# Kernel tuning notes

Measured on AMD Instinct MI355X. Metric: run time of the kernel, lower is better.

## Reference

```python
"""Hybrid bidirectional encoder trunk (DEPTH layers) applied to two request groups with the same weights.

Inputs:
  x_prompt   (BATCH, SEQ, D_MODEL)          x_sample   (DEC_BATCH, DEC_SEQ, D_MODEL)
  mem_prompt (BATCH, N_MEM, D_MODEL)        mem_sample (DEC_BATCH, N_MEM, D_MODEL)
  plus the shared parameter arrays.
Outputs: (y_prompt (BATCH, SEQ, D_MODEL), y_sample (DEC_BATCH, DEC_SEQ, D_MODEL)).

Even layers: [short gated conv | sliding-window GQA with sink | memory cross-attn] head groups.
Odd layers:  [axial-rotary GQA | differential attention | memory cross-attn] head groups.
Each layer: pre-RMSNorm -> one combined input projection (branch inputs + SiLU gate path)
-> branches -> concat -> * silu(gate) -> one output projection -> residual add.
"""
import math
import jax, jax.numpy as jnp
from jax import lax
import numpy as np

D_MODEL = 1024
BATCH = 8
SEQ = 8192
DEPTH = 4
DEC_BATCH = 8
DEC_SEQ = 4096

HEAD_DIM = 64
CONV_WIDTH = D_MODEL // 2
CONV_K = 3
SWA_HEADS = D_MODEL // 128
SWA_KV_HEADS = SWA_HEADS // 4
WINDOW = 128
AX_HEADS = D_MODEL // 128
AX_KV_HEADS = AX_HEADS // 4
DIFF_HEADS = D_MODEL // 256
MEM_HEADS = 4
N_MEM = 256
GRID_W = 64
Q_BLOCK = 128
ROPE_THETA = 10000.0
EPS = 1e-6
NEG = -1e30

SWA_Q = SWA_HEADS * HEAD_DIM
SWA_KV = SWA_KV_HEADS * HEAD_DIM
AX_Q = AX_HEADS * HEAD_DIM
AX_KV = AX_KV_HEADS * HEAD_DIM
DIFF_QK = 2 * DIFF_HEADS * HEAD_DIM
DIFF_V = DIFF_HEADS * 2 * HEAD_DIM
MEM_WIDTH = MEM_HEADS * HEAD_DIM
MIX_WIDTH = CONV_WIDTH + SWA_Q + MEM_WIDTH
EVEN_SPLITS = (CONV_WIDTH, CONV_WIDTH, CONV_WIDTH, SWA_Q, SWA_KV, SWA_KV, MEM_WIDTH, MIX_WIDTH)
ODD_SPLITS = (AX_Q, AX_KV, AX_KV, DIFF_QK, DIFF_QK, DIFF_V, MEM_WIDTH, MIX_WIDTH)
IN_WIDTH = sum(EVEN_SPLITS)
N_EVEN = (DEPTH + 1) // 2
N_ODD = DEPTH // 2


def rms_norm(x, g):
    xf = x.astype(jnp.float32)
    y = xf * lax.rsqrt(jnp.mean(xf * xf, axis=-1, keepdims=True) + EPS)
    return (y * g.astype(jnp.float32)).astype(x.dtype)


def heads(t, n):
    return t.reshape(t.shape[:-1] + (n, t.shape[-1] // n))


def split_cols(u, sizes):
    idx = [int(i) for i in np.cumsum(sizes)[:-1]]
    return jnp.split(u, idx, axis=-1)


def rope_angles(pos, dim):
    inv = ROPE_THETA ** (-jnp.arange(0, dim, 2, dtype=jnp.float32) / dim)
    return pos.astype(jnp.float32)[:, None] * inv[None, :]


def apply_rope(x, ang):
    cos = jnp.cos(ang)[None, :, None, :].astype(x.dtype)
    sin = jnp.sin(ang)[None, :, None, :].astype(x.dtype)
    x1, x2 = jnp.split(x, 2, axis=-1)
    return jnp.concatenate([x1 * cos - x2 * sin, x2 * cos + x1 * sin], axis=-1)


def axial_rope(x, row_ang, col_ang):
    half = HEAD_DIM // 2
    return jnp.concatenate([apply_rope(x[..., :half], row_ang),
                            apply_rope(x[..., half:], col_ang)], axis=-1)


def sweep_query_blocks(fn, q):
    b, s = q.shape[:2]
    nb = s // Q_BLOCK
    qb = jnp.moveaxis(q.reshape((b, nb, Q_BLOCK) + q.shape[2:]), 1, 0)
    out = jnp.moveaxis(lax.map(fn, qb), 0, 1)
    return out.reshape((b, s) + out.shape[3:])


def short_conv(gb, gc, hc, w):
    inner = gc * hc
    p = jnp.pad(inner, ((0, 0), (1, 1), (0, 0)))
    conv = p[:, :-2] * w[0] + p[:, 1:-1] * w[1] + p[:, 2:] * w[2]
    return gb * conv


def window_attention(q, k, v, sink):
    b, s, h, d = q.shape
    hkv = k.shape[2]
    g = h // hkv
    nb = s // WINDOW
    qb = q.reshape(b, nb, WINDOW, hkv, g, d)

    def band(t):
        tp = jnp.pad(t.reshape(b, nb, WINDOW, hkv, d), ((0, 0), (1, 1), (0, 0), (0, 0), (0, 0)))
        return jnp.concatenate([tp[:, :-2], tp[:, 1:-1], tp[:, 2:]], axis=2)

    kb, vb = band(k), band(v)
    sc = jnp.einsum('bnqkgd,bnjkd->bnkgqj', qb, kb, preferred_element_type=jnp.float32) * (d ** -0.5)
    blk = jnp.arange(nb)[:, None, None]
    qpos = blk * WINDOW + jnp.arange(WINDOW)[None, :, None]
    kpos = (blk - 1) * WINDOW + jnp.arange(3 * WINDOW)[None, None, :]
    mask = (jnp.abs(qpos - kpos) <= WINDOW) & (kpos >= 0) & (kpos < s)
    sc = jnp.where(mask[None, :, None, None], sc, NEG)
    sink_l = jnp.broadcast_to(sink.astype(jnp.float32).reshape(1, 1, hkv, g, 1, 1), sc.shape[:-1] + (1,))
    p = jax.nn.softmax(jnp.concatenate([sc, sink_l], axis=-1), axis=-1)[..., :-1]
    o = jnp.einsum('bnkgqj,bnjkd->bnqkgd', p.astype(v.dtype), vb)
    return o.reshape(b, s, h * d)


def dense_gqa(q, k, v):
    b, s, h, d = q.shape
    hkv = k.shape[2]
    g = h // hkv
    scale = d ** -0.5

    def block(qi):
        sc = jnp.einsum('bqkgd,bskd->bkgqs', qi, k, preferred_element_type=jnp.float32) * scale
        p = jax.nn.softmax(sc, axis=-1).astype(v.dtype)
        return jnp.einsum('bkgqs,bskd->bqkgd', p, v)

    o = sweep_query_blocks(block, q.reshape(b, s, hkv, g, d))
    return o.reshape(b, s, h * d)


def diff_attention(q, k, v, lam_vec, subln_g, layer):
    b, s, h2, d = q.shape
    h = h2 // 2
    lambda_init = 0.8 - 0.6 * math.exp(-0.3 * layer)
    lv = lam_vec.astype(jnp.float32)
    lam = jnp.exp(jnp.sum(lv[0] * lv[1])) - jnp.exp(jnp.sum(lv[2] * lv[3])) + lambda_init
    scale = d ** -0.5

    def block(qi):
        sc = jnp.einsum('bqhd,bshd->bhqs', qi, k, preferred_element_type=jnp.float32) * scale
        p = jax.nn.softmax(sc, axis=-1).reshape(b, h, 2, qi.shape[1], s)
        a = p[:, :, 0] - lam * p[:, :, 1]
        return jnp.einsum('bhqs,bshe->bqhe', a.astype(v.dtype), v)

    o = sweep_query_blocks(block, q)
    o = rms_norm(o, subln_g) * (1.0 - lambda_init)
    return o.reshape(b, s, h * 2 * d)


def memory_attention(q, mk, mv):
    b, s, hm, d = q.shape
    sc = jnp.einsum('bqhd,bmhd->bhqm', q, mk, preferred_element_type=jnp.float32) * (d ** -0.5)
    p = jax.nn.softmax(sc, axis=-1).astype(mv.dtype)
    return jnp.einsum('bhqm,bmhd->bqhd', p, mv).reshape(b, s, hm * d)


def trunk(x, mem, norm_g, w_in, w_out, mem_norm_g, w_mem_kv, mem_qk_g, conv_w, swa_qk_g,
          swa_sink, ax_qk_g, diff_qk_g, diff_lambda, diff_subln_g):
    b, s, _ = x.shape
    rows = s // GRID_W
    ang_1d = rope_angles(jnp.arange(s), HEAD_DIM)
    row_ang = rope_angles(jnp.repeat(jnp.arange(rows), GRID_W), HEAD_DIM // 2)
    col_ang = rope_angles(jnp.tile(jnp.arange(GRID_W), rows), HEAD_DIM // 2)
    for l in range(DEPTH):
        h = rms_norm(x, norm_g[l])
        u = h @ w_in[l]
        mkv = rms_norm(mem, mem_norm_g[l]) @ w_mem_kv[l]
        mk, mv = jnp.split(mkv, 2, axis=-1)
        mk = rms_norm(heads(mk, MEM_HEADS), mem_qk_g[l, 1])
        mv = heads(mv, MEM_HEADS)
        if l % 2 == 0:
            e = l // 2
            gb, gc, hc, q, k, v, mq, z = split_cols(u, EVEN_SPLITS)
            y1 = short_conv(gb, gc, hc, conv_w[e])
            q = apply_rope(rms_norm(heads(q, SWA_HEADS), swa_qk_g[e, 0]), ang_1d)
            k = apply_rope(rms_norm(heads(k, SWA_KV_HEADS), swa_qk_g[e, 1]), ang_1d)
            y2 = window_attention(q, k, heads(v, SWA_KV_HEADS), swa_sink[e])
        else:
            o = l // 2
            q, k, v, dq, dk, dv, mq, z = split_cols(u, ODD_SPLITS)
            q = axial_rope(rms_norm(heads(q, AX_HEADS), ax_qk_g[o, 0]), row_ang, col_ang)
            k = axial_rope(rms_norm(heads(k, AX_KV_HEADS), ax_qk_g[o, 1]), row_ang, col_ang)
            y1 = dense_gqa(q, k, heads(v, AX_KV_HEADS))
            dq = apply_rope(rms_norm(heads(dq, 2 * DIFF_HEADS), diff_qk_g[o, 0]), ang_1d)
            dk = apply_rope(rms_norm(heads(dk, 2 * DIFF_HEADS), diff_qk_g[o, 1]), ang_1d)
            y2 = diff_attention(dq, dk, heads(dv, DIFF_HEADS), diff_lambda[o], diff_subln_g[o], l)
        mq = rms_norm(heads(mq, MEM_HEADS), mem_qk_g[l, 0])
        ym = memory_attention(mq, mk, mv)
        y = jnp.concatenate([y1, y2, ym], axis=-1)
        x = x + (y * jax.nn.silu(z)) @ w_out[l]
    return x


def setup_inputs(seed: int = 0) -> dict:
    key = jax.random.key(seed)
    ks = jax.random.split(key, 18)
    f32 = jnp.float32
    nrm = lambda k, shp, sc: jax.random.normal(k, shp, f32) * sc
    gain = lambda k, shp: 1.0 + 0.02 * jax.random.normal(k, shp, f32)
    return {
        'x_prompt': nrm(ks[0], (BATCH, SEQ, D_MODEL), 1.0),
        'x_sample': nrm(ks[1], (DEC_BATCH, DEC_SEQ, D_MODEL), 1.0),
        'mem_prompt': nrm(ks[2], (BATCH, N_MEM, D_MODEL), 1.0),
        'mem_sample': nrm(ks[3], (DEC_BATCH, N_MEM, D_MODEL), 1.0),
        'norm_g': gain(ks[4], (DEPTH, D_MODEL)),
        'w_in': nrm(ks[5], (DEPTH, D_MODEL, IN_WIDTH), D_MODEL ** -0.5),
        'w_out': nrm(ks[6], (DEPTH, MIX_WIDTH, D_MODEL), MIX_WIDTH ** -0.5),
        'mem_norm_g': gain(ks[7], (DEPTH, D_MODEL)),
        'w_mem_kv': nrm(ks[8], (DEPTH, D_MODEL, 2 * MEM_WIDTH), D_MODEL ** -0.5),
        'mem_qk_g': gain(ks[9], (DEPTH, 2, HEAD_DIM)),
        'conv_w': nrm(ks[10], (N_EVEN, CONV_K, CONV_WIDTH), CONV_K ** -0.5),
        'swa_qk_g': gain(ks[11], (N_EVEN, 2, HEAD_DIM)),
        'swa_sink': nrm(ks[12], (N_EVEN, SWA_HEADS), 0.5),
        'ax_qk_g': gain(ks[13], (N_ODD, 2, HEAD_DIM)),
        'diff_qk_g': gain(ks[14], (N_ODD, 2, HEAD_DIM)),
        'diff_lambda': nrm(ks[15], (N_ODD, 4, HEAD_DIM), 0.1),
        'diff_subln_g': gain(ks[16], (N_ODD, 2 * HEAD_DIM)),
    }


def reference(x_prompt, x_sample, mem_prompt, mem_sample, norm_g, w_in, w_out, mem_norm_g,
              w_mem_kv, mem_qk_g, conv_w, swa_qk_g, swa_sink, ax_qk_g, diff_qk_g,
              diff_lambda, diff_subln_g):
    y_prompt = trunk(x_prompt, mem_prompt, norm_g, w_in, w_out, mem_norm_g, w_mem_kv, mem_qk_g,
                     conv_w, swa_qk_g, swa_sink, ax_qk_g, diff_qk_g, diff_lambda, diff_subln_g)
    y_sample = trunk(x_sample, mem_sample, norm_g, w_in, w_out, mem_norm_g, w_mem_kv, mem_qk_g,
                     conv_w, swa_qk_g, swa_sink, ax_qk_g, diff_qk_g, diff_lambda, diff_subln_g)
    return (y_prompt, y_sample)
```

## Files before the change

### kernel.hip

```cpp
#include <hip/hip_runtime.h>
#include <hip/hip_cooperative_groups.h>
#include <cstdint>
#include <cstdio>
namespace cg = cooperative_groups;

#ifndef MULTI_LAUNCH
#define MULTI_LAUNCH 0
#endif

#ifndef PROBE_ODD
#define PROBE_ODD 0
#endif
#ifndef PROBE_EVEN
#define PROBE_EVEN 0
#endif
#ifndef PROBE_GIN
#define PROBE_GIN 0
#endif
#define DI __device__ __forceinline__
#define LAS __attribute__((address_space(3)))
typedef unsigned short bf16_t;
typedef short bf16x8 __attribute__((ext_vector_type(8)));
typedef short s16x4 __attribute__((ext_vector_type(4)));
typedef float f32x16 __attribute__((ext_vector_type(16)));
typedef float f32x4 __attribute__((ext_vector_type(4)));
typedef unsigned u32x4 __attribute__((ext_vector_type(4)));
typedef unsigned u32x2 __attribute__((ext_vector_type(2)));

constexpr int NTOK = 98304, NTOKP = 65536, UW = 3840, DM = 1024, MIXW = 1280;
constexpr int NTHREADS = 512;
constexpr int AT = 256;
constexpr int LDS_BYTES = 131072 + 32768;
constexpr float EPSF = 1e-6f;
constexpr float LOG2E = 1.4426950408889634f;
constexpr int NPHASE = 13;

struct Params {
  const float *xp, *xs, *memp, *mems, *norm_g, *w_in, *w_out, *mem_norm_g, *w_mem_kv, *mem_qk_g, *conv_w, *swa_qk_g,
      *swa_sink, *ax_qk_g, *diff_qk_g, *diff_lambda, *diff_subln_g;
  float* out;
  bf16_t *u, *xb, *wt_in, *wt_out, *wt_mem, *memb, *memkv;
  float *rstd, *rstd_mem, *tab1c, *tab1s, *tabac, *tabas, *lam;
  int phase_lo, phase_hi, probe, pad_;
};

typedef __bf16 bf16x2_t __attribute__((ext_vector_type(2)));
typedef float f32x2 __attribute__((ext_vector_type(2)));
DI unsigned cvtpk(float lo, float hi) { f32x2 v = {lo, hi}; bf16x2_t b = __builtin_convertvector(v, bf16x2_t); return __builtin_bit_cast(unsigned, b); }
DI float bf2f(unsigned short b) { return __uint_as_float(((unsigned)b) << 16); }
DI float bflo(unsigned w) { return __uint_as_float(w << 16); }
DI float bfhi(unsigned w) { return __uint_as_float(w & 0xffff0000u); }
DI int ltid() { int t; asm volatile("v_mov_b32 %0, %1" : "=v"(t) : "v"(threadIdx.x)); return t; }
DI int crow(int i, int h) { return (i & 3) + 8 * (i >> 2) + 4 * h; }
DI float swapmax(float v) { auto rr = __builtin_amdgcn_permlane32_swap(__float_as_uint(v), __float_as_uint(v), false, false); return fmaxf(__uint_as_float(rr[0]), __uint_as_float(rr[1])); }
DI float swapsum(float v) { auto rr = __builtin_amdgcn_permlane32_swap(__float_as_uint(v), __float_as_uint(v), false, false); return __uint_as_float(rr[0]) + __uint_as_float(rr[1]); }
DI float shx(float v, int lane, int o) { return __int_as_float(__builtin_amdgcn_ds_bpermute(((lane ^ o) & 63) << 2, __float_as_int(v))); }
DI float silu(float z) { return z / (1.f + __expf(-z)); }
#define MFMA32(a, b, c) __builtin_amdgcn_mfma_f32_32x32x16_bf16((a), (b), (c), 0, 0, 0)

DI void tok_info(int t, int& S, int& seq0, int& pos, int& sq) {
  if (t < NTOKP) { S = 8192; seq0 = t & ~8191; pos = t & 8191; sq = t >> 13; }
  else { int tt = t - NTOKP; S = 4096; seq0 = NTOKP + (tt & ~4095); pos = tt & 4095; sq = 8 + (tt >> 12); }
}

DI void transpose_tile(char* lds, const float* src, const float* g, bf16_t* dst, int K, int N, int k0, int n0) {
  float* tile = (float*)lds;
  const int tid = ltid(), a = tid >> 6, b = tid & 63;
#pragma unroll 4
  for (int i = 0; i < 8; ++i) { int kk = i * 8 + a; float v = src[(size_t)(k0 + kk) * N + n0 + b]; if (g) v *= g[k0 + kk]; tile[kk * 65 + b] = v; }
  __syncthreads();
#pragma unroll 4
  for (int i = 0; i < 8; ++i) { int nn = i * 8 + a; float v = tile[b * 65 + nn]; dst[(size_t)(n0 + nn) * K + k0 + b] = (bf16_t)(cvtpk(v, v) & 0xffffu); }
  __syncthreads();
}

DI void norm_rows(const float* src, bf16_t* dst, float* ssq, int row_begin, int row_end, int gw, int nw) {
  const int lane = ltid() & 63;
  for (int row = row_begin + gw; row < row_end; row += nw) {
    const float* s = src + (size_t)(row - row_begin) * DM; bf16_t* d = dst + (size_t)row * DM;
    f32x4 v[4]; float ss = 0.f;
#pragma unroll
    for (int j = 0; j < 4; ++j) { v[j] = *(const f32x4*)(s + (lane + 64 * j) * 4); ss += v[j][0] * v[j][0] + v[j][1] * v[j][1] + v[j][2] * v[j][2] + v[j][3] * v[j][3]; }
#pragma unroll
    for (int o = 32; o > 0; o >>= 1) ss += shx(ss, lane, o);
    const float rs = ssq ? 1.f : rsqrtf(ss * (1.f / DM) + EPSF);
#pragma unroll
    for (int j = 0; j < 4; ++j) { u32x2 w; w.x = cvtpk(v[j][0] * rs, v[j][1] * rs); w.y = cvtpk(v[j][2] * rs, v[j][3] * rs); *(u32x2*)(d + (lane + 64 * j) * 4) = w; }
    if (ssq && lane == 0) ssq[row] = ss;
  }
}

DI void phase_prep(char* lds, const Params& p) {
  const int T_IN = 4 * 16 * 60, T_OUT = 4 * 20 * 16, T_MEM = 4 * 16 * 8;
  for (int t = blockIdx.x; t < T_IN + T_OUT + T_MEM; t += gridDim.x) {
    if (t < T_IN) { int l = t / 960, r = t % 960, kt = r / 60, nt = r % 60;
      transpose_tile(lds, p.w_in + (size_t)l * DM * UW, p.norm_g + l * DM, p.wt_in + (size_t)l * UW * DM, DM, UW, kt * 64, nt * 64); }
    else if (t < T_IN + T_OUT) { int tt = t - T_IN; int l = tt / 320, r = tt % 320, kt = r / 16, nt = r % 16;
      transpose_tile(lds, p.w_out + (size_t)l * MIXW * DM, nullptr, p.wt_out + (size_t)l * DM * MIXW, MIXW, DM, kt * 64, nt * 64); }
    else { int tt = t - T_IN - T_OUT; int l = tt / 128, r = tt % 128, kt = r / 8, nt = r % 8;
      transpose_tile(lds, p.w_mem_kv + (size_t)l * DM * 512, p.mem_norm_g + l * DM, p.wt_mem + (size_t)l * 512 * DM, DM, 512, kt * 64, nt * 64); }
  }
  const int gw = blockIdx.x * 8 + (ltid() >> 6), nw = gridDim.x * 8;
  norm_rows(p.memp, p.memb, nullptr, 0, 2048, gw, nw);
  norm_rows(p.mems, p.memb, nullptr, 2048, 4096, gw, nw);
  norm_rows(p.xp, p.xb, p.rstd, 0, NTOKP, gw, nw);
  norm_rows(p.xs, p.xb, p.rstd, NTOKP, NTOK, gw, nw);
  const int gt = blockIdx.x * NTHREADS + ltid(), nt_ = gridDim.x * NTHREADS;
  for (int i = gt; i < 8192 * 32; i += nt_) { int pos = i >> 5, f = i & 31; float inv = powf(10000.f, -(float)(2 * f) / 64.f); float ang = (float)pos * inv; p.tab1c[i] = cosf(ang); p.tab1s[i] = sinf(ang); }
  for (int i = gt; i < 128 * 16; i += nt_) { int pos = i >> 4, f = i & 15; float inv = powf(10000.f, -(float)(2 * f) / 32.f); float ang = (float)pos * inv; p.tabac[i] = cosf(ang); p.tabas[i] = sinf(ang); }
  if (blockIdx.x == 0 && ltid() < 64) {
    const int lane = ltid();
    for (int o = 0; o < 2; ++o) {
      const float* lv = p.diff_lambda + o * 256;
      float a = lv[lane] * lv[64 + lane], b = lv[128 + lane] * lv[192 + lane];
#pragma unroll
      for (int s = 32; s > 0; s >>= 1) { a += shx(a, lane, s); b += shx(b, lane, s); }
      float li = 0.8f - 0.6f * expf(-0.3f * (float)(2 * o + 1));
      if (lane == 0) { p.lam[o * 2] = expf(a) - expf(b) + li; p.lam[o * 2 + 1] = 1.f - li; }
      float g0 = fabsf(p.ax_qk_g[o * 128 + lane]), g1 = fabsf(p.ax_qk_g[o * 128 + 64 + lane]);
      float g2 = fabsf(p.diff_qk_g[o * 128 + lane]), g3 = fabsf(p.diff_qk_g[o * 128 + 64 + lane]);
#pragma unroll
      for (int s = 32; s > 0; s >>= 1) { g0 = fmaxf(g0, shx(g0, lane, s)); g1 = fmaxf(g1, shx(g1, lane, s)); g2 = fmaxf(g2, shx(g2, lane, s)); g3 = fmaxf(g3, shx(g3, lane, s)); }
      if (lane == 0) { p.lam[8 + o * 2] = 8.f * g0 * g1 * 1.02f * LOG2E; p.lam[8 + o * 2 + 1] = 8.f * g2 * g3 * 1.02f * LOG2E; }
    }
  }
}

struct GemmDesc { const bf16_t* A; const bf16_t* Bt; int lda, K, mtiles, ntiles, remap, seg2; };
enum { EPI_IN = 0, EPI_MEM = 1, EPI_OUT = 2 };

DI void head_store(f32x16 v0, f32x16 v1, float rs, int mode, const float* gain, const Params& p, int pos, bf16_t* obase, int ldo, char* stg_wg) {
  const int tid_ = ltid(), lane = tid_ & 63, r = lane & 31, h = lane >> 5;
  char* stg = stg_wg + (tid_ >> 6) * 4096;
  v0 *= rs; v1 *= rs;
  if (mode) {
    float ss = 0.f;
#pragma unroll
    for (int i = 0; i < 16; ++i) ss += v0[i] * v0[i] + v1[i] * v1[i];
    ss = swapsum(ss);
    const float inv = rsqrtf(ss * (1.f / 64.f) + EPSF);
#pragma unroll
    for (int g4 = 0; g4 < 4; ++g4) {
      const f32x4 ga = *(const f32x4*)(gain + 8 * g4 + 4 * h), gb = *(const f32x4*)(gain + 32 + 8 * g4 + 4 * h);
#pragma unroll
      for (int j = 0; j < 4; ++j) { v0[4 * g4 + j] *= inv * ga[j]; v1[4 * g4 + j] *= inv * gb[j]; }
    }
    if (mode == 2) {
#pragma unroll
      for (int g4 = 0; g4 < 4; ++g4) {
        const f32x4 c = *(const f32x4*)(p.tab1c + pos * 32 + 8 * g4 + 4 * h), s = *(const f32x4*)(p.tab1s + pos * 32 + 8 * g4 + 4 * h);
#pragma unroll
        for (int j = 0; j < 4; ++j) { const int i = 4 * g4 + j; const float x1 = v0[i], x2 = v1[i]; v0[i] = x1 * c[j] - x2 * s[j]; v1[i] = x2 * c[j] + x1 * s[j]; }
      }
    } else if (mode == 3) {
      const int row = pos >> 6, col = pos & 63;
#pragma unroll
      for (int g4 = 0; g4 < 2; ++g4) {
        const f32x4 c0 = *(const f32x4*)(p.tabac + row * 16 + 8 * g4 + 4 * h), s0 = *(const f32x4*)(p.tabas + row * 16 + 8 * g4 + 4 * h);
        const f32x4 c1 = *(const f32x4*)(p.tabac + col * 16 + 8 * g4 + 4 * h), s1 = *(const f32x4*)(p.tabas + col * 16 + 8 * g4 + 4 * h);
#pragma unroll
        for (int j = 0; j < 4; ++j) { const int i = 4 * g4 + j;
          float x1 = v0[i], x2 = v0[i + 8]; v0[i] = x1 * c0[j] - x2 * s0[j]; v0[i + 8] = x2 * c0[j] + x1 * s0[j];
          x1 = v1[i]; x2 = v1[i + 8]; v1[i] = x1 * c1[j] - x2 * s1[j]; v1[i + 8] = x2 * c1[j] + x1 * s1[j]; }
      }
    }
  }
#pragma unroll
  for (int g4 = 0; g4 < 4; ++g4) {
    u32x2 w0, w1; w0.x = cvtpk(v0[4 * g4], v0[4 * g4 + 1]); w0.y = cvtpk(v0[4 * g4 + 2], v0[4 * g4 + 3]);
    w1.x = cvtpk(v1[4 * g4], v1[4 * g4 + 1]); w1.y = cvtpk(v1[4 * g4 + 2], v1[4 * g4 + 3]);
    *(u32x2*)(stg + r * 128 + ((g4 ^ (r & 7)) << 4) + h * 8) = w0;
    *(u32x2*)(stg + r * 128 + (((4 + g4) ^ (r & 7)) << 4) + h * 8) = w1;
  }
#pragma unroll
  for (int j = 0; j < 4; ++j) {
    const int row = (lane >> 3) + 8 * j, ch = lane & 7;
    const u32x4 w = *(const u32x4*)(stg + row * 128 + ((ch ^ (row & 7)) << 4));
    *(u32x4*)(obase + (size_t)row * ldo + ch * 8) = w;
  }
}

DI int in_mode(const Params& p, int layer, int n_h, const float*& gain) {
  int mode = 0; gain = p.mem_qk_g;
  if ((layer & 1) == 0) { const int e = layer >> 1;
    if (n_h >= 1536 && n_h < 2048) { mode = 2; gain = p.swa_qk_g + (e * 2) * 64; }
    else if (n_h >= 2048 && n_h < 2176) { mode = 2; gain = p.swa_qk_g + (e * 2 + 1) * 64; }
    else if (n_h >= 2304 && n_h < 2560) { mode = 1; gain = p.mem_qk_g + (layer * 2) * 64; }
  } else { const int o = layer >> 1;
    if (n_h < 512) { mode = 3; gain = p.ax_qk_g + (o * 2) * 64; }
    else if (n_h < 640) { mode = 3; gain = p.ax_qk_g + (o * 2 + 1) * 64; }
    else if (n_h >= 768 && n_h < 1280) { mode = 2; gain = p.diff_qk_g + (o * 2) * 64; }
    else if (n_h >= 1280 && n_h < 1792) { mode = 2; gain = p.diff_qk_g + (o * 2 + 1) * 64; }
    else if (n_h >= 2304 && n_h < 2560) { mode = 1; gain = p.mem_qk_g + (layer * 2) * 64; }
  }
  return mode;
}

template <int EPI>
DI void gemm_phase(char* lds, const Params& p, const GemmDesc g, int layer) {
  const int tid = ltid(), lane = tid & 63, wid = tid >> 6, wm = wid >> 1, wn = wid & 1, r = lane & 31, h = lane >> 5;
  const int srow = tid >> 3, sch = tid & 7;
  const int soff = srow * 128 + ((sch ^ ((srow >> 1) & 7)) << 4);
  const int nk = g.K >> 6;
  const int ntile = g.mtiles * g.ntiles;
  const bool banded = ((gridDim.x & 7) == 0) && ((g.mtiles & 63) == 0);
  const int nx = banded ? 8 : 1, bx = blockIdx.x % nx, bi = blockIdx.x / nx, nbx = gridDim.x / nx;
  const int per_band = 8 * g.ntiles;
  const int qtot = ntile / nx;
  int q = bi;
  if (q >= qtot) return;
  int mt, nt;
#define G_TILE(qq, MT, NT) do { if (banded) { const int bl_ = (qq) / per_band, rem_ = (qq) - bl_ * per_band; NT = rem_ >> 3; MT = (bl_ * 8 + bx) * 8 + (rem_ & 7); } \
    else { MT = (qq) / g.ntiles; NT = (qq) - MT * g.ntiles; } } while (0)
#define G_LOAD(AG, BG, kt, RA, RB) do { const int k0_ = (kt) * 64; int ac_ = k0_; if (g.remap) ac_ = k0_ < 512 ? k0_ : (k0_ < 1024 ? g.seg2 + k0_ - 512 : 2304 + k0_ - 1024); \
    _Pragma("unroll") for (int i = 0; i < 4; ++i) { RA[i] = *(const u32x4*)(AG + (size_t)(64 * i) * g.lda + ac_); RB[i] = *(const u32x4*)(BG + (size_t)(64 * i) * g.K + k0_); } } while (0)
#define G_WRITE(buf, RA, RB) do { _Pragma("unroll") for (int i = 0; i < 4; ++i) { *(u32x4*)(lds + (buf) * 65536 + i * 8192 + soff) = RA[i]; *(u32x4*)(lds + (buf) * 65536 + 32768 + i * 8192 + soff) = RB[i]; } } while (0)
#define G_COMPUTE(buf) do { _Pragma("unroll") for (int ks = 0; ks < 4; ++ks) { const int co_ = ((2 * ks + h) ^ ((r >> 1) & 7)) << 4; \
      const char* la_ = lds + (buf) * 65536 + (wm * 64 + r) * 128 + co_; const char* lb_ = lds + (buf) * 65536 + 32768 + (wn * 128 + r) * 128 + co_; \
      bf16x8 fa_[2], fb_[4]; fa_[0] = *(const bf16x8*)(la_); fa_[1] = *(const bf16x8*)(la_ + 4096); \
      _Pragma("unroll") for (int ni = 0; ni < 4; ++ni) fb_[ni] = *(const bf16x8*)(lb_ + ni * 4096); \
      _Pragma("unroll") for (int ni = 0; ni < 4; ++ni) { acc[0][ni] = MFMA32(fb_[ni], fa_[0], acc[0][ni]); acc[1][ni] = MFMA32(fb_[ni], fa_[1], acc[1][ni]); } } } while (0)
  G_TILE(q, mt, nt);
  const bf16_t* Ag = g.A + (size_t)(mt * 256 + srow) * g.lda + sch * 8;
  const bf16_t* Bg = g.Bt + (size_t)(nt * 256 + srow) * g.K + sch * 8;
  u32x4 ra0[4], rb0[4];
  G_LOAD(Ag, Bg, 0, ra0, rb0); G_WRITE(0, ra0, rb0); G_LOAD(Ag, Bg, 1, ra0, rb0); __syncthreads();
  for (;;) {
    const int qn = q + nbx; const bool has_next = qn < qtot;
    int mtn = mt, ntn = nt; if (has_next) G_TILE(qn, mtn, ntn);
    const bf16_t* Agn = g.A + (size_t)(mtn * 256 + srow) * g.lda + sch * 8;
    const bf16_t* Bgn = g.Bt + (size_t)(ntn * 256 + srow) * g.K + sch * 8;
    f32x16 acc[2][4];
#pragma unroll
    for (int a = 0; a < 2; ++a)
#pragma unroll
      for (int b = 0; b < 4; ++b)
#pragma unroll
        for (int i = 0; i < 16; ++i) acc[a][b][i] = 0.f;
    for (int kt = 0; kt < nk; kt += 2) {
      const bool last = kt + 2 >= nk;
      G_WRITE(1, ra0, rb0);
      if (!last) G_LOAD(Ag, Bg, kt + 2, ra0, rb0); else if (has_next) G_LOAD(Agn, Bgn, 0, ra0, rb0);
      G_COMPUTE(0);
      __syncthreads();
      if (!last || has_next) G_WRITE(0, ra0, rb0);
      if (!last) G_LOAD(Ag, Bg, kt + 3, ra0, rb0); else if (has_next) G_LOAD(Agn, Bgn, 1, ra0, rb0);
      G_COMPUTE(1);
      __syncthreads();
    }
    const int n_w = nt * 256 + wn * 128;
    if (EPI == EPI_IN) {
#pragma unroll
      for (int hu = 0; hu < 2; ++hu) {
        const int n_h = n_w + 64 * hu; const float* gain; const int mode = in_mode(p, layer, n_h, gain);
#pragma unroll
        for (int mi = 0; mi < 2; ++mi) {
          const int t = mt * 256 + wm * 64 + mi * 32 + r;
          int S, seq0, pos, sq; tok_info(t, S, seq0, pos, sq);
          const float rs = rsqrtf(p.rstd[(layer & 1) * NTOK + t] * (1.f / DM) + EPSF);
          head_store(acc[mi][2 * hu], acc[mi][2 * hu + 1], rs, mode, gain, p, pos, p.u + (size_t)(t - r) * UW + n_h, UW, lds + 131072);
        }
      }
    } else if (EPI == EPI_MEM) {
#pragma unroll
      for (int hu = 0; hu < 2; ++hu) {
        const int n_h = n_w + 64 * hu, l = n_h >> 9, c = n_h & 511;
        const int mode = c < 256 ? 1 : 0; const float* gain = p.mem_qk_g + (l * 2 + 1) * 64;
#pragma unroll
        for (int mi = 0; mi < 2; ++mi) {
          const int row = mt * 256 + wm * 64 + mi * 32 + r;
          head_store(acc[mi][2 * hu], acc[mi][2 * hu + 1], 1.f, mode, gain, p, 0, p.memkv + (size_t)(row - r) * 2048 + n_h, 2048, lds + 131072);
        }
      }
    } else {
      const int tid_ = ltid(), lane = tid_ & 63, r = lane & 31, h = lane >> 5;
      char* stg = lds + 131072 + (tid_ >> 6) * 4096;
#pragma unroll
      for (int mi = 0; mi < 2; ++mi) {
        const int t0 = mt * 256 + wm * 64 + mi * 32;
        const float* xin0 = layer == 0 ? (t0 < NTOKP ? p.xp + (size_t)t0 * DM : p.xs + (size_t)(t0 - NTOKP) * DM) : p.out + (size_t)t0 * DM;
        float* xo0 = p.out + (size_t)t0 * DM;
        bf16_t* xb0 = p.xb + (size_t)t0 * DM;
        float ssj[4] = {0.f, 0.f, 0.f, 0.f};
#pragma unroll
        for (int ni = 0; ni < 4; ++ni) {
#pragma unroll
          for (int g4 = 0; g4 < 4; ++g4) {
            f32x4 v; v[0] = acc[mi][ni][4 * g4]; v[1] = acc[mi][ni][4 * g4 + 1]; v[2] = acc[mi][ni][4 * g4 + 2]; v[3] = acc[mi][ni][4 * g4 + 3];
            *(f32x4*)(stg + r * 128 + (((2 * g4 + h) ^ (r & 7)) << 4)) = v;
          }
#pragma unroll
          for (int j = 0; j < 4; ++j) {
            const int row = (lane >> 3) + 8 * j, ch = lane & 7;
            const f32x4 a = *(const f32x4*)(stg + row * 128 + ((ch ^ (row & 7)) << 4));
            const size_t off = (size_t)row * DM + n_w + ni * 32 + ch * 4;
            f32x4 xv = *(const f32x4*)(xin0 + off);
            xv += a;
            *(f32x4*)(xo0 + off) = xv;
            if (layer < 3) {
              u32x2 w; w.x = cvtpk(xv[0], xv[1]); w.y = cvtpk(xv[2], xv[3]);
              *(u32x2*)(xb0 + off) = w;
              ssj[j] += xv[0] * xv[0] + xv[1] * xv[1] + xv[2] * xv[2] + xv[3] * xv[3];
            }
          }
        }
        if (layer < 3) {
#pragma unroll
          for (int j = 0; j < 4; ++j) {
            float v = ssj[j];
            v += shx(v, lane, 1); v += shx(v, lane, 2); v += shx(v, lane, 4);
            if ((lane & 7) == 0) atomicAdd(p.rstd + ((layer + 1) & 1) * NTOK + t0 + (lane >> 3) + 8 * j, v);
          }
        }
      }
    }
    if (!has_next) break;
    q = qn; mt = mtn; nt = ntn; Ag = Agn; Bg = Bgn;
  }
#undef G_TILE
#undef G_LOAD
#undef G_WRITE
#undef G_COMPUTE
}

enum { AM_PLAIN = 0, AM_SWA = 1, AM_DIFF = 2 };
struct AttnJob {
  const bf16_t* q;
  const bf16_t* k[2];
  const bf16_t* v;
  int ldk, ldv;
  int tile_lo, tile_hi;
  float m_init, l_init;
  int qpos0;
  bf16_t* o;
  const bf16_t* z;
  float lam, oscale;
  const float* subg;
  int dry;
};

template <int DV, int MODE>
DI void attn_finalize(char* lds, const AttnJob& J, f32x16 (&O)[DV / 32], const float lt, const int wid, const int r, const int h) {
  constexpr int NDV = DV / 32;
  const float inv = 1.f / lt;
  if (MODE != AM_DIFF) {
// ... 154 lines not shown
#pragma unroll
        for (int ks = 0; ks < 4; ++ks) {
#pragma unroll
          for (int d = 0; d < NDV; ++d) {
            const s16x4 lo = __builtin_amdgcn_ds_read_tr16_b64_v4i16((LAS s16x4*)(Vl + ks * 2 * NDV * 512 + d * 512));
            const s16x4 hi = __builtin_amdgcn_ds_read_tr16_b64_v4i16((LAS s16x4*)(Vl + ks * 2 * NDV * 512 + d * 512 + 256));
            vf[ks][d] = __builtin_shufflevector(lo, hi, 0, 1, 2, 3, 4, 5, 6, 7);
          }
        }
#pragma unroll
        for (int ks = 0; ks < 4; ++ks) {
#pragma unroll
          for (int d = 0; d < NDV; ++d) O[d] = MFMA32(vf[ks][d], pf[ks], O[d]);
        }
        __builtin_amdgcn_sched_group_barrier(0x100, 4 * NDV, 0); __builtin_amdgcn_sched_group_barrier(0x008, NDV, 0);
        __builtin_amdgcn_sched_group_barrier(0x100, 2 * NDV, 0); __builtin_amdgcn_sched_group_barrier(0x008, NDV, 0);
        __builtin_amdgcn_sched_group_barrier(0x100, 2 * NDV, 0); __builtin_amdgcn_sched_group_barrier(0x008, 2 * NDV, 0);
      } else {
      if (FIXM) {
#pragma unroll
        for (int ks = 0; ks < 4; ++ks) Osum = MFMA32(ones, pf[ks], Osum);
      }
#pragma unroll
      for (int ks = 0; ks < 4; ++ks)
#pragma unroll
        for (int d = 0; d < NDV; ++d) {
          const s16x4 lo = __builtin_amdgcn_ds_read_tr16_b64_v4i16((LAS s16x4*)(Vl + ks * 2 * NDV * 512 + d * 512));
          const s16x4 hi = __builtin_amdgcn_ds_read_tr16_b64_v4i16((LAS s16x4*)(Vl + ks * 2 * NDV * 512 + d * 512 + 256));
          const bf16x8 vf = __builtin_shufflevector(lo, hi, 0, 1, 2, 3, 4, 5, 6, 7);
          O[d] = MFMA32(vf, pf[ks], O[d]);
        }
      }
    }
  };
  for (int it = 0; it < nt; it += 2) {
    if (ONESET) {
      A_WRITE(1, rk0, rv0);
      if (it + 2 < nt) A_LOAD(J.tile_lo + it + 2, rk0, rv0);
      compute(0, J.tile_lo + it);
      __syncthreads();
      if (it + 2 < nt) A_WRITE(0, rk0, rv0);
      if (it + 3 < nt) A_LOAD(J.tile_lo + it + 3, rk0, rv0);
      compute(1, J.tile_lo + it + 1);
      __syncthreads();
    } else if (DEEP2) {
      if (it + 2 < nt) A_LOAD(J.tile_lo + it + 2, rk0, rv0);
      compute(0, J.tile_lo + it);
      A_WRITE(1, rk1, rv1);
      __syncthreads();
      if (it + 3 < nt) A_LOAD(J.tile_lo + it + 3, rk1, rv1);
      compute(1, J.tile_lo + it + 1);
      if (it + 2 < nt) A_WRITE(0, rk0, rv0);
      __syncthreads();
    } else {
      compute(0, J.tile_lo + it);
      __builtin_amdgcn_sched_barrier(0);
      A_LOAD(J.tile_lo + it + 1, rk0, rv0); A_WRITE(1, rk0, rv0);
      __syncthreads();
      compute(1, J.tile_lo + it + 1);
      __builtin_amdgcn_sched_barrier(0);
      if (it + 2 < nt) { A_LOAD(J.tile_lo + it + 2, rk0, rv0); A_WRITE(0, rk0, rv0); }
      __syncthreads();
    }
  }
#undef A_LOAD
#undef A_WRITE
  if (J.dry) return;
  const float lt = swapsum(l);
  attn_finalize<DV, MODE>(lds, J, O, lt, wid, r, h);
}

template <int DV, int NK, int MODE, int GRP>
DI void attn_pipe(char* lds_wg, const AttnJob& J) {
  constexpr int NDV = DV / 32;
  constexpr float C = 0.125f * LOG2E;
  constexpr int KST = NK * 8192, VST = DV * 128, VB = 2 * KST;
  const int tid_wg = ltid(), tid = tid_wg & (AT - 1), lane = tid & 63, wid = tid >> 6, r = lane & 31, h = lane >> 5;
  char* lds = lds_wg + GRP * 65536;
  const int kstream = (NK == 2) ? (wid & 1) : 0;
  bf16x8 qf[4];
  const bf16_t* qrow = J.q + (size_t)r * UW + 8 * h;
#pragma unroll
  for (int ds = 0; ds < 4; ++ds) qf[ds] = *(const bf16x8*)(qrow + 16 * ds);
  f32x16 O[NDV], Osum;
#pragma unroll
  for (int d = 0; d < NDV; ++d)
#pragma unroll
    for (int i = 0; i < 16; ++i) O[d][i] = 0.f;
#pragma unroll
  for (int i = 0; i < 16; ++i) Osum[i] = 0.f;
  const bf16x8 ones = {0x3F80, 0x3F80, 0x3F80, 0x3F80, 0x3F80, 0x3F80, 0x3F80, 0x3F80};
  const float nm = -J.m_init;
  const int ksrow = tid >> 3, ksch = tid & 7;
  const int kpi = (ksrow & ~12) | ((ksrow & 4) << 1) | ((ksrow & 8) >> 1);
  const int ksoff = kpi * 128 + ((ksch ^ ((kpi >> 1) & 7)) << 4);
  constexpr int VCH = DV / 8, VI = (64 * VCH) / AT;
  const int vkey0 = tid / VCH, vc8 = (tid % VCH) * 8;
  u32x4 rk0[NK][2], rv0[VI], rk1[NK][2], rv1[VI];
#define K_LOAD(t, rk) do { const size_t kb_ = (size_t)(t) * 64; \
    _Pragma("unroll") for (int s = 0; s < NK; ++s) _Pragma("unroll") for (int i = 0; i < 2; ++i) rk[s][i] = *(const u32x4*)(J.k[s] + (kb_ + ksrow + 32 * i) * J.ldk + ksch * 8); } while (0)
#define V_LOAD(t, rv) do { const size_t kb_ = (size_t)(t) * 64; \
    _Pragma("unroll") for (int i = 0; i < VI; ++i) rv[i] = *(const u32x4*)(J.v + (kb_ + vkey0 + (AT / VCH) * i) * J.ldv + vc8); } while (0)
#define K_WRITE(st, rk) do { char* b_ = lds + (st) * KST; \
    _Pragma("unroll") for (int s = 0; s < NK; ++s) _Pragma("unroll") for (int i = 0; i < 2; ++i) *(u32x4*)(b_ + s * 8192 + i * 4096 + ksoff) = rk[s][i]; } while (0)
#define V_WRITE(st, rv) do { char* b_ = lds + VB + (st) * VST; \
    _Pragma("unroll") for (int i = 0; i < VI; ++i) { const int key_ = vkey0 + (AT / VCH) * i; \
      *(u32x4*)(b_ + ((key_ >> 3) * NDV + (vc8 >> 5)) * 512 + (key_ & 7) * 64 + (vc8 & 31) * 2) = rv[i]; } } while (0)
  const int nt = J.tile_hi - J.tile_lo, t0 = J.tile_lo;
  const int i16 = lane & 15;
  const int vrd = h * NDV * 512 + (i16 >> 2) * 64 + (((lane >> 4) & 1) * 16 + (i16 & 3) * 4) * 2;
  auto qk = [&](const int kst, f32x16& sA, f32x16& sB) __attribute__((always_inline)) {
    const char* Kl = lds + kst * KST + kstream * 8192 + r * 128;
#pragma unroll
    for (int i = 0; i < 16; ++i) { sA[i] = 0.f; sB[i] = 0.f; }
    bf16x8 ka[4], kb[4];
#pragma unroll
    for (int ds = 0; ds < 4; ++ds) { const int co = ((2 * ds + h) ^ ((r >> 1) & 7)) << 4; ka[ds] = *(const bf16x8*)(Kl + co); kb[ds] = *(const bf16x8*)(Kl + 4096 + co); }
    __builtin_amdgcn_sched_barrier(0);
#pragma unroll
    for (int ds = 0; ds < 4; ++ds) { sA = MFMA32(ka[ds], qf[ds], sA); sB = MFMA32(kb[ds], qf[ds], sB); }
  };
  auto smpv = [&](const int vst, f32x16& sA, f32x16& sB) __attribute__((always_inline)) {
    const char* Vl = lds + VB + vst * VST + vrd;
    bf16x8 vf[4][NDV];
#pragma unroll
    for (int ks = 0; ks < 4; ++ks)
#pragma unroll
      for (int d = 0; d < NDV; ++d) {
        const s16x4 lo = __builtin_amdgcn_ds_read_tr16_b64_v4i16((LAS s16x4*)(Vl + ks * 2 * NDV * 512 + d * 512));
        const s16x4 hi = __builtin_amdgcn_ds_read_tr16_b64_v4i16((LAS s16x4*)(Vl + ks * 2 * NDV * 512 + d * 512 + 256));
        vf[ks][d] = __builtin_shufflevector(lo, hi, 0, 1, 2, 3, 4, 5, 6, 7);
      }
    __builtin_amdgcn_sched_barrier(0);
#pragma unroll
    for (int i = 0; i < 16; ++i) { sA[i] = __builtin_amdgcn_exp2f(fmaf(sA[i], C, nm)); sB[i] = __builtin_amdgcn_exp2f(fmaf(sB[i], C, nm)); }
    bf16x8 pf[4];
    { u32x4 w;
      w.x = cvtpk(sA[0], sA[1]); w.y = cvtpk(sA[2], sA[3]); w.z = cvtpk(sA[4], sA[5]); w.w = cvtpk(sA[6], sA[7]); pf[0] = __builtin_bit_cast(bf16x8, w);
      w.x = cvtpk(sA[8], sA[9]); w.y = cvtpk(sA[10], sA[11]); w.z = cvtpk(sA[12], sA[13]); w.w = cvtpk(sA[14], sA[15]); pf[1] = __builtin_bit_cast(bf16x8, w);
      w.x = cvtpk(sB[0], sB[1]); w.y = cvtpk(sB[2], sB[3]); w.z = cvtpk(sB[4], sB[5]); w.w = cvtpk(sB[6], sB[7]); pf[2] = __builtin_bit_cast(bf16x8, w);
      w.x = cvtpk(sB[8], sB[9]); w.y = cvtpk(sB[10], sB[11]); w.z = cvtpk(sB[12], sB[13]); w.w = cvtpk(sB[14], sB[15]); pf[3] = __builtin_bit_cast(bf16x8, w); }
#pragma unroll
    for (int ks = 0; ks < 4; ++ks) Osum = MFMA32(ones, pf[ks], Osum);
#pragma unroll
    for (int ks = 0; ks < 4; ++ks)
#pragma unroll
      for (int d = 0; d < NDV; ++d) O[d] = MFMA32(vf[ks][d], pf[ks], O[d]);
  };
  K_LOAD(t0, rk0); V_LOAD(t0, rv0); K_LOAD(t0 + 1, rk1);
  K_WRITE(0, rk0); V_WRITE(0, rv0); K_WRITE(1, rk1);
  if (2 < nt) K_LOAD(t0 + 2, rk0);
  V_LOAD(t0 + 1, rv0);
  __syncthreads();
  f32x16 eA, eB, oA, oB;
  qk(0, eA, eB);
  __syncthreads();
  for (int j = 0; j < nt; j += 2) {
    if (j + 3 < nt) K_LOAD(t0 + j + 3, rk1);
    if (j + 2 < nt) V_LOAD(t0 + j + 2, rv1);
    qk(1, oA, oB);
    __builtin_amdgcn_sched_barrier(0);
    smpv(0, eA, eB);
    if (j + 2 < nt) K_WRITE(0, rk0);
    V_WRITE(1, rv0);
    __syncthreads();
    if (j + 4 < nt) K_LOAD(t0 + j + 4, rk0);
    if (j + 3 < nt) V_LOAD(t0 + j + 3, rv0);
    if (j + 2 < nt) qk(0, eA, eB);
    __builtin_amdgcn_sched_barrier(0);
    smpv(1, oA, oB);
    if (j + 3 < nt) K_WRITE(1, rk1);
    if (j + 2 < nt) V_WRITE(0, rv1);
    __syncthreads();
  }
#undef K_LOAD
#undef V_LOAD
#undef K_WRITE
#undef V_WRITE
  if (J.dry) return;
  attn_finalize<DV, MODE>(lds, J, O, Osum[0], wid, r, h);
}

#define PIPE_CALL(DV, NK, MODE) do { if (grp) attn_pipe<DV, NK, MODE, 1>(lds, J); else attn_pipe<DV, NK, MODE, 0>(lds, J); } while (0)
#define ATTN_CALL(DV, NK, MODE, FIXM) do { if (grp) attn_job<DV, NK, MODE, FIXM, 1>(lds, J); else attn_job<DV, NK, MODE, FIXM, 0>(lds, J); } while (0)
DI void mem_jobs(char* lds, const Params& p, int layer, int dry) {
  const int grp = __builtin_amdgcn_readfirstlane(ltid() >> 8);
  const int wid = (ltid() >> 6) & 3, vb = blockIdx.x * 2 + grp, vg = gridDim.x * 2;
  for (int job = vb; job < 768 * 4; job += vg) {
    const int qb = job >> 2, hm = job & 3, t0 = qb * 128;
    int S, seq0, pos, sq; tok_info(t0, S, seq0, pos, sq);
    AttnJob J;
    bf16_t* qo = p.u + (size_t)(t0 + 32 * wid) * UW + 2304 + hm * 64;
    J.q = qo; J.o = qo; J.z = p.u + (size_t)(t0 + 32 * wid) * UW + 2560 + 1024 + hm * 64;
    J.k[0] = J.k[1] = p.memkv + (size_t)(sq * 256) * 2048 + layer * 512 + hm * 64; J.v = J.k[0] + 256; J.ldk = J.ldv = 2048;
    J.tile_lo = 0; J.tile_hi = 4; J.m_init = -1e30f; J.l_init = 0.f; J.qpos0 = 0; J.lam = 0.f; J.oscale = 0.f; J.subg = nullptr; J.dry = dry;
    ATTN_CALL(64, 1, AM_PLAIN, false);
  }
}

DI void phase_mix_even(char* lds, const Params& p, int layer, int dry) {
  const int grp = __builtin_amdgcn_readfirstlane(ltid() >> 8);
  const int e = layer >> 1, wid = (ltid() >> 6) & 3, vb = blockIdx.x * 2 + grp, vg = gridDim.x * 2;
  for (int job = vb; job < 768 * 8; job += vg) {
    const int qb = job >> 3, hq = job & 7, kvh = hq >> 2, t0 = qb * 128;
    int S, seq0, pos, sq; tok_info(t0, S, seq0, pos, sq);
    AttnJob J;
    bf16_t* qo = p.u + (size_t)(t0 + 32 * wid) * UW + 1536 + hq * 64;
    J.q = qo; J.o = qo; J.z = p.u + (size_t)(t0 + 32 * wid) * UW + 2560 + 512 + hq * 64;
    J.k[0] = J.k[1] = p.u + (size_t)seq0 * UW + 2048 + kvh * 64; J.v = p.u + (size_t)seq0 * UW + 2176 + kvh * 64; J.ldk = J.ldv = UW;
    const int pt = pos >> 6;
    J.tile_lo = pt - 2 < 0 ? 0 : pt - 2; J.tile_hi = pt + 4 > (S >> 6) ? (S >> 6) : pt + 4;
    J.m_init = p.swa_sink[e * 8 + hq] * LOG2E; J.l_init = 1.f; J.qpos0 = pos + 32 * wid; J.lam = 0.f; J.oscale = 0.f; J.subg = nullptr; J.dry = dry;
    ATTN_CALL(64, 1, AM_SWA, false);
  }
  mem_jobs(lds, p, layer, dry);
  const float* cw = p.conv_w + e * 3 * 512;
  for (int idx = blockIdx.x * NTHREADS + ltid(); idx < NTOK * 64; idx += gridDim.x * NTHREADS) {
    const int t = idx >> 6, c0 = (idx & 63) * 8;
    int S, seq0, pos, sq; tok_info(t, S, seq0, pos, sq);
    bf16_t* ur = p.u + (size_t)t * UW;
    float ic[8], il[8], ir[8];
    { const u32x4 a = *(const u32x4*)(ur + 512 + c0), b = *(const u32x4*)(ur + 1024 + c0);
#pragma unroll
      for (int j = 0; j < 4; ++j) { ic[2 * j] = bflo(a[j]) * bflo(b[j]); ic[2 * j + 1] = bfhi(a[j]) * bfhi(b[j]); } }
    if (pos > 0) { const u32x4 a = *(const u32x4*)(ur - UW + 512 + c0), b = *(const u32x4*)(ur - UW + 1024 + c0);
#pragma unroll
      for (int j = 0; j < 4; ++j) { il[2 * j] = bflo(a[j]) * bflo(b[j]); il[2 * j + 1] = bfhi(a[j]) * bfhi(b[j]); } }
    else {
#pragma unroll
      for (int j = 0; j < 8; ++j) il[j] = 0.f; }
    if (pos < S - 1) { const u32x4 a = *(const u32x4*)(ur + UW + 512 + c0), b = *(const u32x4*)(ur + UW + 1024 + c0);
#pragma unroll
      for (int j = 0; j < 4; ++j) { ir[2 * j] = bflo(a[j]) * bflo(b[j]); ir[2 * j + 1] = bfhi(a[j]) * bfhi(b[j]); } }
    else {
#pragma unroll
      for (int j = 0; j < 8; ++j) ir[j] = 0.f; }
    const u32x4 gbw = *(const u32x4*)(ur + c0), zw = *(const u32x4*)(ur + 2560 + c0);
    float y[8];
#pragma unroll
    for (int j = 0; j < 8; ++j) {
      const float gb = (j & 1) ? bfhi(gbw[j >> 1]) : bflo(gbw[j >> 1]);
      const float z = (j & 1) ? bfhi(zw[j >> 1]) : bflo(zw[j >> 1]);
      const float cv = il[j] * cw[c0 + j] + ic[j] * cw[512 + c0 + j] + ir[j] * cw[1024 + c0 + j];
      y[j] = gb * cv * silu(z);
    }
    u32x4 w; w.x = cvtpk(y[0], y[1]); w.y = cvtpk(y[2], y[3]); w.z = cvtpk(y[4], y[5]); w.w = cvtpk(y[6], y[7]);
    if (!dry) *(u32x4*)(ur + c0) = w;
  }
}

DI void phase_mix_odd(char* lds, const Params& p, int layer, int dry) {
  const int grp = __builtin_amdgcn_readfirstlane(ltid() >> 8);
  const int o = layer >> 1, wid = (ltid() >> 6) & 3;
  const int nx = (gridDim.x & 7) == 0 ? 8 : 1, bx = blockIdx.x % nx, bi = (blockIdx.x / nx) * 2 + grp, nbx = (gridDim.x / nx) * 2;
  const float mb_dense = p.lam[8 + o * 2], mb_diff = p.lam[8 + o * 2 + 1];
  const bool fix_dense = mb_dense < 43.f, fix_diff = mb_diff < 43.f;
#pragma unroll 1
  for (int part = 0; part < 2; ++part) {
    const int gshift = part ? 7 : 8, nv = (16 / nx) << gshift;
#pragma unroll 1
    for (int v = bi; v < nv; v += nbx) {
      const int j = ((bx + nx * (v >> gshift)) << gshift) + (v & ((1 << gshift) - 1));
      int g, qb, kvh, seq0, S;
      if (!part) { g = j & 3; qb = (j >> 2) & 63; kvh = (j >> 8) & 1; seq0 = (j >> 9) * 8192; S = 8192; }
      else { g = j & 3; qb = (j >> 2) & 31; kvh = (j >> 7) & 1; seq0 = NTOKP + (j >> 8) * 4096; S = 4096; }
      const int hq = kvh * 4 + g, t0 = seq0 + qb * 128 + 32 * wid;
      AttnJob J;
      bf16_t* qo = p.u + (size_t)t0 * UW + hq * 64;
      J.q = qo; J.o = qo; J.z = p.u + (size_t)t0 * UW + 2560 + hq * 64;
      J.k[0] = J.k[1] = p.u + (size_t)seq0 * UW + 512 + kvh * 64; J.v = p.u + (size_t)seq0 * UW + 640 + kvh * 64; J.ldk = J.ldv = UW;
      J.tile_lo = 0; J.tile_hi = S >> 6; J.l_init = 0.f; J.qpos0 = 0; J.lam = 0.f; J.oscale = 0.f; J.subg = nullptr; J.dry = dry;
      if (fix_dense) { J.m_init = mb_dense; ATTN_CALL(64, 1, AM_PLAIN, true); }
      else { J.m_init = -1e30f; ATTN_CALL(64, 1, AM_PLAIN, false); }
    }
  }
  const float lam = p.lam[o * 2], osc = p.lam[o * 2 + 1];
#pragma unroll 1
  for (int part = 0; part < 2; ++part) {
    const int gshift = part ? 6 : 7, nv = (32 / nx) << gshift;
#pragma unroll 1
    for (int v = bi; v < nv; v += nbx) {
      const int j = ((bx + nx * (v >> gshift)) << gshift) + (v & ((1 << gshift) - 1));
      int qb, hh, seq0, S;
      if (!part) { qb = j & 127; hh = (j >> 7) & 3; seq0 = (j >> 9) * 8192; S = 8192; }
      else { qb = j & 63; hh = (j >> 6) & 3; seq0 = NTOKP + (j >> 8) * 4096; S = 4096; }
      const int mp = wid & 1, sub = wid >> 1, t0 = seq0 + qb * 64 + sub * 32;
      AttnJob J;
      J.q = p.u + (size_t)t0 * UW + 768 + (2 * hh + mp) * 64;
      J.o = p.u + (size_t)t0 * UW + 768 + hh * 128; J.z = p.u + (size_t)t0 * UW + 2560 + 512 + hh * 128;
      J.k[0] = p.u + (size_t)seq0 * UW + 1280 + (2 * hh) * 64; J.k[1] = J.k[0] + 64; J.v = p.u + (size_t)seq0 * UW + 1792 + hh * 128; J.ldk = J.ldv = UW;
      J.tile_lo = 0; J.tile_hi = S >> 6; J.l_init = 0.f; J.qpos0 = 0; J.lam = lam; J.oscale = osc; J.subg = p.diff_subln_g + o * 128; J.dry = dry;
      if (fix_diff) { J.m_init = mb_diff; ATTN_CALL(128, 2, AM_DIFF, true); }
      else { J.m_init = -1e30f; ATTN_CALL(128, 2, AM_DIFF, false); }
    }
  }
  mem_jobs(lds, p, layer, dry);
}

DI void phase_norm(const Params& p) {
  const int gw = blockIdx.x * 8 + (ltid() >> 6), nw = gridDim.x * 8;
  norm_rows(p.out, p.xb, p.rstd, 0, NTOK, gw, nw);
}

__global__ void __launch_bounds__(NTHREADS, 2) fwd_kernel(Params p) {
  __shared__ __attribute__((aligned(16))) char lds[LDS_BYTES];
  int ph = p.phase_lo;
  if (ph == 0) {
    phase_prep(lds, p);
    ph = 1;
#if !MULTI_LAUNCH
    if (ph < p.phase_hi) cg::this_grid().sync();
#endif
  }
  for (; ph < p.phase_hi; ++ph) {
    {
      const int l = (ph - 1) / 3, s = (ph - 1) - 3 * l;
      if (s == 0) {
        if (l == 0) { GemmDesc g{p.memb, p.wt_mem, DM, DM, 16, 8, 0, 0}; gemm_phase<EPI_MEM>(lds, p, g, 0); }
        GemmDesc g{p.xb, p.wt_in + (size_t)l * UW * DM, DM, DM, NTOK / 256, UW / 256, 0, 0};
        const int nrep = ((p.probe >> 2) & 1) + 1;
#pragma unroll 1
        for (int rep = 0; rep < nrep; ++rep) gemm_phase<EPI_IN>(lds, p, g, l);
      } else if (s == 1) {
        const int nrep = ((l & 1) ? (p.probe & 1) : ((p.probe >> 1) & 1)) + 1;
#pragma unroll 1
        for (int rep = 0; rep < nrep; ++rep) {
          const int dry = rep + 1 < nrep;
          if (rep == 0) {
            float* z = p.rstd + ((l + 1) & 1) * NTOK;
            for (int i = blockIdx.x * NTHREADS + ltid(); i < NTOK; i += gridDim.x * NTHREADS) z[i] = 0.f;
          }
          if (__builtin_amdgcn_readfirstlane(ltid()) >= 256) __builtin_amdgcn_s_setprio(1);
          if (l & 1) phase_mix_odd(lds, p, l, dry); else phase_mix_even(lds, p, l, dry);
          __builtin_amdgcn_s_setprio(0);
        }
      } else if (s == 2) {
        GemmDesc g{p.u, p.wt_out + (size_t)l * DM * MIXW, UW, MIXW, NTOK / 256, DM / 256, 1, (l & 1) ? 768 : 1536};
        gemm_phase<EPI_OUT>(lds, p, g, l);
      }
    }
#if !MULTI_LAUNCH
    if (ph + 1 < p.phase_hi) cg::this_grid().sync();
#endif
  }
}

extern "C" void kernel_launch(void* const* d_in, const int* in_sizes, int n_in, void* d_out, int out_size, void* d_ws, size_t ws_size,
                              hipStream_t stream) {
  static int grid_blocks = 0;
  if (!grid_blocks) {
    int dev = 0, cus = 0, per_cu = 0;
    hipGetDevice(&dev);
    hipDeviceGetAttribute(&cus, hipDeviceAttributeMultiprocessorCount, dev);
    hipOccupancyMaxActiveBlocksPerMultiprocessor(&per_cu, fwd_kernel, NTHREADS, 0);
    if (per_cu > 1) per_cu = 1;
    if (per_cu < 1) per_cu = 1;
    int cap = cus * per_cu; if (cap > 256) cap = 256;
    grid_blocks = 8; while (grid_blocks * 2 <= cap) grid_blocks *= 2;
  }
  Params p{};
  p.xp = (const float*)d_in[0]; p.xs = (const float*)d_in[1]; p.memp = (const float*)d_in[2]; p.mems = (const float*)d_in[3];
  p.norm_g = (const float*)d_in[4]; p.w_in = (const float*)d_in[5]; p.w_out = (const float*)d_in[6]; p.mem_norm_g = (const float*)d_in[7];
  p.w_mem_kv = (const float*)d_in[8]; p.mem_qk_g = (const float*)d_in[9]; p.conv_w = (const float*)d_in[10]; p.swa_qk_g = (const float*)d_in[11];
  p.swa_sink = (const float*)d_in[12]; p.ax_qk_g = (const float*)d_in[13]; p.diff_qk_g = (const float*)d_in[14]; p.diff_lambda = (const float*)d_in[15];
  p.diff_subln_g = (const float*)d_in[16];
  p.out = (float*)d_out;
  char* w = (char*)d_ws; size_t off = 0;
  auto take = [&](size_t bytes) { char* r = w + off; off += (bytes + 255) & ~(size_t)255; return r; };
  p.u = (bf16_t*)take((size_t)NTOK * UW * 2);
  p.xb = (bf16_t*)take((size_t)NTOK * DM * 2);
  p.wt_in = (bf16_t*)take((size_t)4 * UW * DM * 2);
  p.wt_out = (bf16_t*)take((size_t)4 * DM * MIXW * 2);
  p.wt_mem = (bf16_t*)take((size_t)2048 * DM * 2);
  p.memb = (bf16_t*)take((size_t)4096 * DM * 2);
  p.memkv = (bf16_t*)take((size_t)4096 * 2048 * 2);
  p.rstd = (float*)take((size_t)NTOK * 4 * 2);
  p.rstd_mem = (float*)take(4096 * 4);
  p.tab1c = (float*)take(8192 * 32 * 4); p.tab1s = (float*)take(8192 * 32 * 4);
  p.tabac = (float*)take(128 * 16 * 4); p.tabas = (float*)take(128 * 16 * 4);
  p.lam = (float*)take(256);
  if (off > ws_size) { fprintf(stderr, "workspace too small: need %zu have %zu\n", off, ws_size); return; }
#if MULTI_LAUNCH
  for (int ph = 0; ph < NPHASE; ++ph) {
    p.phase_lo = ph; p.phase_hi = ph + 1;
    hipLaunchKernelGGL(fwd_kernel, dim3(grid_blocks), dim3(NTHREADS), 0, stream, p);
  }
#else
  p.phase_lo = 0; p.phase_hi = NPHASE; p.probe = PROBE_ODD | (PROBE_EVEN << 1) | (PROBE_GIN << 2);
  void* args[] = {&p};
  hipError_t e = hipLaunchCooperativeKernel((void*)fwd_kernel, dim3(grid_blocks), dim3(NTHREADS), args, 0, stream);
  if (e != hipSuccess) fprintf(stderr, "cooperative launch failed: %s (grid %d)\n", hipGetErrorString(e), grid_blocks);
#endif
}
```

Before: 15.98 ms.

## Replace cooperative grid sync with hierarchical per-XCD atomic barrier

Replaces cg::this_grid().sync() between phases with a custom two-level barrier. Blocks first arrive on a counter for their XCC (read from a hardware register), and one leader per XCD then joins a top-level counter. A census at kernel start counts blocks per XCD, and the barrier words are cleared with a memset before each launch. The aim is to cut cross-die atomic traffic and barrier latency across the 12 phase boundaries, in exchange for a spin-timeout escape path that could break correctness silently and the cost of the extra memset.

```diff
diff --git a/kernel.hip b/kernel.hip
--- a/kernel.hip
+++ b/kernel.hip
@@ -41,6 +41,7 @@
   float* out;
   bf16_t *u, *xb, *wt_in, *wt_out, *wt_mem, *memb, *memkv;
   float *rstd, *rstd_mem, *tab1c, *tab1s, *tabac, *tabas, *lam;
+  unsigned* bar;
   int phase_lo, phase_hi, probe, pad_;
 };
 
@@ -801,8 +802,66 @@
   norm_rows(p.out, p.xb, p.rstd, 0, NTOK, gw, nw);
 }
 
+#define XB_TMO      128
+#define XB_XCNT(j)  (256  + 64 * (j))
+#define XB_XSUB(j)  (1280 + 64 * (j))
+#define XB_XGEN(j)  (2304 + 64 * (j))
+#define XB_TOP      3328
+#define XB_TOPGEN   3392
+#define XB_STATE    4096
+#define XB_WORDS    8192
+#define XB_SPIN_CAP (1u << 18)
+DI unsigned xb_ld(unsigned* p) { return __hip_atomic_load(p, __ATOMIC_RELAXED, __HIP_MEMORY_SCOPE_AGENT); }
+DI unsigned xb_add(unsigned* p, unsigned v) { return __hip_atomic_fetch_add(p, v, __ATOMIC_RELAXED, __HIP_MEMORY_SCOPE_AGENT); }
+DI unsigned xb_xcc_id() { return (unsigned)__builtin_amdgcn_s_getreg((3 << 11) | 20) & 0xFu; }
+#define XB_SPIN(cond, bar) do { unsigned _sp = 0; while (cond) { __builtin_amdgcn_s_sleep(1); \
+    if ((++_sp & 255u) == 0u) { if (xb_ld(&(bar)[XB_TMO])) break; if (_sp > XB_SPIN_CAP) { atomicAdd(&(bar)[XB_TMO], 1u); break; } } } } while (0)
+DI void xb_census(unsigned* bar, unsigned x, unsigned& nloc, unsigned& nx) {
+  const unsigned G = gridDim.x;
+  unsigned sum, cnt, mine, sp = 0u;
+  for (;;) {
+    sum = 0u; cnt = 0u; mine = 0u;
+#pragma unroll
+    for (unsigned j = 0; j < 16; ++j) { const unsigned c = xb_ld(&bar[XB_XCNT(j)]); sum += c; cnt += (c > 0u) ? 1u : 0u; mine = (j == x) ? c : mine; }
+    if (sum == G) break;
+    __builtin_amdgcn_s_sleep(1);
+    if ((++sp & 255u) == 0u) { if (xb_ld(&bar[XB_TMO])) break; if (sp > XB_SPIN_CAP) { atomicAdd(&bar[XB_TMO], 1u); break; } }
+  }
+  nloc = mine > 0u ? mine : 1u; nx = cnt > 0u ? cnt : 1u;
+}
+DI void xcd_barrier(unsigned* bar) {
+  asm volatile("s_waitcnt vmcnt(0)" ::: "memory");
+  __syncthreads();
+  if (threadIdx.x == 0) {
+    __builtin_amdgcn_s_waitcnt(0);
+    const unsigned x = xb_xcc_id();
+    unsigned* st = bar + XB_STATE + 2 * blockIdx.x;
+    unsigned nloc = xb_ld(st), nx = xb_ld(st + 1);
+    if (nloc == 0u) { xb_census(bar, x, nloc, nx); __hip_atomic_store(st, nloc, __ATOMIC_RELAXED, __HIP_MEMORY_SCOPE_AGENT); __hip_atomic_store(st + 1, nx, __ATOMIC_RELAXED, __HIP_MEMORY_SCOPE_AGENT); }
+    const unsigned old = xb_add(&bar[XB_XSUB(x)], 1u);
+    const unsigned gen = old / nloc;
+    if (old + 1u == (gen + 1u) * nloc) {
+      __builtin_amdgcn_fence(__ATOMIC_RELEASE, "agent");
+      asm volatile("s_waitcnt vmcnt(0)" ::: "memory");
+      const unsigned og = xb_add(&bar[XB_TOP], 1u);
+      const unsigned tg = og / nx;
+      if (og + 1u == (tg + 1u) * nx) xb_add(&bar[XB_TOPGEN], 1u);
+      else XB_SPIN(xb_ld(&bar[XB_TOPGEN]) == tg, bar);
+      __builtin_amdgcn_fence(__ATOMIC_ACQUIRE, "agent");
+      xb_add(&bar[XB_XGEN(x)], 1u);
+      asm volatile("s_waitcnt vmcnt(0)" ::: "memory");
+    } else {
+      XB_SPIN(xb_ld(&bar[XB_XGEN(x)]) == gen, bar);
+      __builtin_amdgcn_fence(__ATOMIC_ACQUIRE, "agent");
+      asm volatile("s_waitcnt vmcnt(0)" ::: "memory");
+    }
+  }
+  __syncthreads();
+}
+
 __global__ void __launch_bounds__(NTHREADS, 2) fwd_kernel(Params p) {
   __shared__ __attribute__((aligned(16))) char lds[LDS_BYTES];
+  if (threadIdx.x == 0) (void)xb_add(&p.bar[XB_XCNT(xb_xcc_id())], 1u);
   int ph = p.phase_lo;
   if (ph == 0) {
     phase_prep(lds, p);
@@ -839,7 +898,7 @@
       }
     }
 #if !MULTI_LAUNCH
-    if (ph + 1 < p.phase_hi) cg::this_grid().sync();
+    if (ph + 1 < p.phase_hi) xcd_barrier(p.bar);
 #endif
   }
 }
@@ -878,6 +937,7 @@
   p.tab1c = (float*)take(8192 * 32 * 4); p.tab1s = (float*)take(8192 * 32 * 4);
   p.tabac = (float*)take(128 * 16 * 4); p.tabas = (float*)take(128 * 16 * 4);
   p.lam = (float*)take(256);
+  p.bar = (unsigned*)take(XB_WORDS * 4);
   if (off > ws_size) { fprintf(stderr, "workspace too small: need %zu have %zu\n", off, ws_size); return; }
 #if MULTI_LAUNCH
   for (int ph = 0; ph < NPHASE; ++ph) {
@@ -885,6 +945,7 @@
     hipLaunchKernelGGL(fwd_kernel, dim3(grid_blocks), dim3(NTHREADS), 0, stream, p);
   }
 #else
+  hipMemsetAsync(p.bar, 0, XB_WORDS * 4, stream);
   p.phase_lo = 0; p.phase_hi = NPHASE; p.probe = PROBE_ODD | (PROBE_EVEN << 1) | (PROBE_GIN << 2);
   void* args[] = {&p};
   hipError_t e = hipLaunchCooperativeKernel((void*)fwd_kernel, dim3(grid_blocks), dim3(NTHREADS), args, 0, stream);
```

Result: no change. 15.87 ms (-0.7%).
